# Kernel tuning notes

Hardware: AMD Instinct MI355X
Metric: run time of the kernel (lower is better)

Reference implementation:

```python
"""Hybrid bidirectional encoder trunk of DEPTH sandwich-normalised layers.

Each layer is one parallel-branch mixer sub-layer on the pre-normed input h:
  A: chunked multi-head gMLP spatial gating (full 128x128 position mixing per group)
  B: bidirectional chunked gated linear attention (GLA), one scan per direction
  C: differential attention with a shared T5 relative-position bias
All branch inputs come from ONE combined input projection. Each branch output is
multiplied by a SiLU gate path, projected to D_MODEL, merged by per-channel
sigmoid gates computed from h, and passed through one output projection. The
post-RMSNorm of that result is added to the residual stream.
Input x: (BATCH, SEQ, D_MODEL) float32. Output: (BATCH, SEQ, D_MODEL).
"""
import math
import jax
import jax.numpy as jnp
from jax import lax

D_MODEL = 2048
BATCH = 8
SEQ = 2048
DEPTH = 2

BRANCH_WIDTH = D_MODEL
N_BRANCH = 3
EPS = 1e-6
GMLP_CHUNK = 128
GMLP_GROUPS = 8
GMLP_GROUP_CH = BRANCH_WIDTH // GMLP_GROUPS
GLA_HEADS = 4
GLA_DK = (BRANCH_WIDTH // 2) // GLA_HEADS
GLA_DV = BRANCH_WIDTH // GLA_HEADS
GLA_RANK = 16
GLA_TAU = 16.0
GLA_CHUNK = 64
DIFF_HEADS = 8
DIFF_HEAD_DIM = BRANCH_WIDTH // (2 * DIFF_HEADS)
DIFF_V_DIM = 2 * DIFF_HEAD_DIM
ATTN_BLOCK = 128
REL_BUCKETS = 32
REL_MAX_DIST = 128
IN_SIZES = (BRANCH_WIDTH, BRANCH_WIDTH, BRANCH_WIDTH,
            GLA_HEADS * GLA_DK, GLA_HEADS * GLA_DK, GLA_HEADS * GLA_DV, BRANCH_WIDTH, 2 * GLA_RANK,
            2 * DIFF_HEADS * DIFF_HEAD_DIM, 2 * DIFF_HEADS * DIFF_HEAD_DIM, DIFF_HEADS * DIFF_V_DIM, BRANCH_WIDTH)
D_IN = sum(IN_SIZES)


def rms_norm(x, g):
    xf = x.astype(jnp.float32)
    y = xf * lax.rsqrt(jnp.mean(xf * xf, axis=-1, keepdims=True) + EPS)
    return (y * g.astype(jnp.float32)).astype(x.dtype)


def layer_norm(x, g, b):
    xf = x.astype(jnp.float32)
    mu = jnp.mean(xf, axis=-1, keepdims=True)
    var = jnp.mean(jnp.square(xf - mu), axis=-1, keepdims=True)
    y = (xf - mu) * lax.rsqrt(var + EPS)
    return (y * g.astype(jnp.float32) + b.astype(jnp.float32)).astype(x.dtype)


def t5_buckets(rel):
    """Bidirectional T5 bucketing of rel = key_pos - query_pos -> int32 in [0, REL_BUCKETS)."""
    nb = REL_BUCKETS // 2
    max_exact = nb // 2
    ret = jnp.where(rel > 0, nb, 0).astype(jnp.int32)
    n = jnp.abs(rel).astype(jnp.int32)
    nf = jnp.maximum(n, 1).astype(jnp.float32)
    large = max_exact + (jnp.log(nf / max_exact) / math.log(REL_MAX_DIST / max_exact)
                         * (nb - max_exact)).astype(jnp.int32)
    large = jnp.minimum(large, nb - 1)
    return ret + jnp.where(n < max_exact, n, large)


def gla_chunked(q, k, v, g):
    """One-direction gated linear attention (inclusive of the current position), chunked.
    q, k, g: (B, S, H, DK); v: (B, S, H, DV); g = per-channel log decay (<= 0).
    S_t = diag(exp(g_t)) S_{t-1} + k_t^T v_t ;  o_t = q_t S_t."""
    out_dtype = v.dtype
    b_, s_, h_, dk = q.shape
    dv = v.shape[-1]
    n_ch = s_ // GLA_CHUNK

    def to_chunks(t):
        return t.astype(jnp.float32).reshape(b_, n_ch, GLA_CHUNK, h_, t.shape[-1]).transpose(1, 0, 3, 2, 4)

    q, k, v, g = (to_chunks(t) for t in (q, k, v, g))
    cum = jnp.cumsum(g, axis=-2)
    ref = cum[..., GLA_CHUNK // 2 - 1:GLA_CHUNK // 2, :]
    last = cum[..., -1:, :]
    scores = jnp.einsum('nbhid,nbhjd->nbhij', q * jnp.exp(cum - ref), k * jnp.exp(ref - cum))
    lower_tri = jnp.tril(jnp.ones((GLA_CHUNK, GLA_CHUNK), dtype=bool))
    scores = jnp.where(lower_tri, scores, 0.0)
    o_intra = jnp.einsum('nbhij,nbhje->nbhie', scores, v)
    q_inter = q * jnp.exp(cum)
    k_state = k * jnp.exp(last - cum)
    chunk_decay = jnp.exp(last[..., 0, :])

    def step(state, xs):
        qn, kn, vn, dn = xs
        o = jnp.einsum('bhid,bhde->bhie', qn, state)
        state = dn[..., None] * state + jnp.einsum('bhid,bhie->bhde', kn, vn)
        return state, o

    state0 = jnp.zeros((b_, h_, dk, dv), jnp.float32)
    _, o_inter = lax.scan(step, state0, (q_inter, k_state, v, chunk_decay))
    o = (o_intra + o_inter).transpose(1, 0, 3, 2, 4).reshape(b_, s_, h_, dv)
    return o.astype(out_dtype)


def diff_attention(q, k, v, rel_bias, lam):
    """Bidirectional differential attention swept over 128-query blocks.
    q, k: (B, S, H, 2, d) (two maps per head); v: (B, S, H, 2d); rel_bias: (REL_BUCKETS, H).
    out = (softmax(q1 k1^T/sqrt(d) + bias) - lam * softmax(q2 k2^T/sqrt(d) + bias)) v"""
    b_, s_, h_, _, d = q.shape
    nb = s_ // ATTN_BLOCK
    qb = q.reshape(b_, nb, ATTN_BLOCK, h_, 2, d).transpose(1, 0, 2, 3, 4, 5)
    starts = jnp.arange(nb, dtype=jnp.int32) * ATTN_BLOCK
    k_pos = jnp.arange(s_, dtype=jnp.int32)
    scale = d ** -0.5

    def block(args):
        qblk, start = args
        q_pos = start + jnp.arange(ATTN_BLOCK, dtype=jnp.int32)
        bucket = t5_buckets(k_pos[None, :] - q_pos[:, None])
        bias = jnp.transpose(rel_bias[bucket], (2, 0, 1)).astype(jnp.float32)
        s = jnp.einsum('bqhcd,bkhcd->bhcqk', qblk, k).astype(jnp.float32) * scale + bias[None, :, None]
        p = jax.nn.softmax(s, axis=-1)
        a = p[:, :, 0] - lam * p[:, :, 1]
        return jnp.einsum('bhqk,bkhe->bqhe', a.astype(v.dtype), v)

    out = lax.map(block, (qb, starts))
    return out.transpose(1, 0, 2, 3, 4).reshape(b_, s_, h_, v.shape[-1])


def setup_inputs(seed: int = 0) -> dict:
    key = jax.random.key(seed)
    ks = jax.random.split(key, 18)
    f32 = jnp.float32
    L = DEPTH
    nrm = lambda k, shp: jax.random.normal(k, shp, f32)
    return {
        "x": nrm(ks[0], (BATCH, SEQ, D_MODEL)),
        "norm_pre": 1.0 + 0.02 * nrm(ks[1], (L, D_MODEL)),
        "w_in": nrm(ks[2], (L, D_MODEL, D_IN)) * D_MODEL ** -0.5,
        "gmlp_ln_g": 1.0 + 0.02 * nrm(ks[3], (L, BRANCH_WIDTH)),
        "gmlp_ln_b": 0.02 * nrm(ks[4], (L, BRANCH_WIDTH)),
        "gmlp_ws": nrm(ks[5], (L, GMLP_GROUPS, GMLP_CHUNK, GMLP_CHUNK)) * GMLP_CHUNK ** -0.5,
        "gmlp_bs": 1.0 + 0.1 * nrm(ks[6], (L, GMLP_GROUPS, GMLP_CHUNK)),
        "gla_wa2": nrm(ks[7], (L, 2, GLA_RANK, GLA_HEADS * GLA_DK)) * GLA_RANK ** -0.5,
        "gla_ba": 0.1 * nrm(ks[8], (L, 2, GLA_HEADS * GLA_DK)),
        "gla_norm": 1.0 + 0.02 * nrm(ks[9], (L, GLA_DV)),
        "diff_lambda": 0.1 * nrm(ks[10], (L, 4, DIFF_HEAD_DIM)),
        "diff_norm": 1.0 + 0.02 * nrm(ks[11], (L, DIFF_V_DIM)),
        "rel_bias": 0.3 * nrm(ks[12], (REL_BUCKETS, DIFF_HEADS)),
        "w_branch": nrm(ks[13], (L, N_BRANCH, BRANCH_WIDTH, D_MODEL)) * BRANCH_WIDTH ** -0.5,
        "w_merge": nrm(ks[14], (L, D_MODEL, N_BRANCH * D_MODEL)) * D_MODEL ** -0.5,
        "b_merge": 0.1 * nrm(ks[15], (L, N_BRANCH * D_MODEL)),
        "w_out": nrm(ks[16], (L, D_MODEL, D_MODEL)) * D_MODEL ** -0.5,
        "norm_post": 1.0 + 0.02 * nrm(ks[17], (L, D_MODEL)),
    }


def reference(x, norm_pre, w_in, gmlp_ln_g, gmlp_ln_b, gmlp_ws, gmlp_bs, gla_wa2, gla_ba, gla_norm,
              diff_lambda, diff_norm, rel_bias, w_branch, w_merge, b_merge, w_out, norm_post):
    B, S, _ = x.shape
    split_points = []
    acc = 0
    for size in IN_SIZES[:-1]:
        acc += size
        split_points.append(acc)
    rev = lambda t: jnp.flip(t, axis=1)

    for l in range(DEPTH):
        h = rms_norm(x, norm_pre[l])
        proj = jnp.einsum('bsd,de->bse', h, w_in[l])
        (a_u, a_v, a_z, b_q, b_k, b_v, b_z, b_lr,
         c_q, c_k, c_v, c_z) = jnp.split(proj, split_points, axis=-1)

        u = jax.nn.gelu(a_u)
        sv = layer_norm(jax.nn.gelu(a_v), gmlp_ln_g[l], gmlp_ln_b[l])
        sv = sv.reshape(B, S // GMLP_CHUNK, GMLP_CHUNK, GMLP_GROUPS, GMLP_GROUP_CH)
        sv = jnp.einsum('gpq,bnqgc->bnpgc', gmlp_ws[l], sv) + gmlp_bs[l].T[None, None, :, :, None]
        y_a = u * sv.reshape(B, S, BRANCH_WIDTH)

        q = b_q.reshape(B, S, GLA_HEADS, GLA_DK) * GLA_DK ** -0.5
        k = b_k.reshape(B, S, GLA_HEADS, GLA_DK)
        v = b_v.reshape(B, S, GLA_HEADS, GLA_DV)
        lr_f = b_lr[..., :GLA_RANK]
        lr_b = b_lr[..., GLA_RANK:]
        g_f = jax.nn.log_sigmoid((jnp.einsum('bsr,rk->bsk', lr_f, gla_wa2[l, 0]) + gla_ba[l, 0])
                                 .astype(jnp.float32)) / GLA_TAU
        g_b = jax.nn.log_sigmoid((jnp.einsum('bsr,rk->bsk', lr_b, gla_wa2[l, 1]) + gla_ba[l, 1])
                                 .astype(jnp.float32)) / GLA_TAU
        g_f = g_f.reshape(B, S, GLA_HEADS, GLA_DK)
        g_b = g_b.reshape(B, S, GLA_HEADS, GLA_DK)
        o_f = gla_chunked(q, k, v, g_f)
        o_b = rev(gla_chunked(rev(q), rev(k), rev(v), rev(g_b)))
        y_b = rms_norm(o_f + o_b, gla_norm[l]).reshape(B, S, GLA_HEADS * GLA_DV)

        lam_init = 0.8 - 0.6 * math.exp(-0.3 * l)
        lv = diff_lambda[l].astype(jnp.float32)
        lam = jnp.exp(jnp.sum(lv[0] * lv[1])) - jnp.exp(jnp.sum(lv[2] * lv[3])) + lam_init
        qc = c_q.reshape(B, S, DIFF_HEADS, 2, DIFF_HEAD_DIM)
        kc = c_k.reshape(B, S, DIFF_HEADS, 2, DIFF_HEAD_DIM)
        vc = c_v.reshape(B, S, DIFF_HEADS, DIFF_V_DIM)
        o_c = diff_attention(qc, kc, vc, rel_bias, lam)
        y_c = (rms_norm(o_c, diff_norm[l]) * (1.0 - lam_init)).reshape(B, S, DIFF_HEADS * DIFF_V_DIM)

        branches = jnp.stack([y_a * jax.nn.silu(a_z), y_b * jax.nn.silu(b_z), y_c * jax.nn.silu(c_z)], axis=2)
        proj_b = jnp.einsum('bsiw,iwd->bsid', branches, w_branch[l])
        gates = jax.nn.sigmoid(jnp.einsum('bsd,de->bse', h, w_merge[l]) + b_merge[l])
        gates = gates.reshape(B, S, N_BRANCH, D_MODEL)
        merged = jnp.sum(gates * proj_b, axis=2)
        out = jnp.einsum('bsd,de->bse', merged, w_out[l])
        x = x + rms_norm(out, norm_post[l])
    return x
```

## Files before the change

kernel.hip:

```cpp
#include <hip/hip_runtime.h>
#include <hip/hip_cooperative_groups.h>
#include <cstdio>
#include <cstdint>
namespace cg = cooperative_groups;

#ifndef MK_ONE_LAUNCH
#define MK_ONE_LAUNCH 1
#endif

#define LAS __attribute__((address_space(3)))
typedef unsigned short bf16_t;
typedef short bf16x8 __attribute__((ext_vector_type(8)));
typedef short s16x4 __attribute__((ext_vector_type(4)));
typedef float f32x4 __attribute__((ext_vector_type(4)));
typedef float f32x2 __attribute__((ext_vector_type(2)));
typedef float f32x16 __attribute__((ext_vector_type(16)));
typedef unsigned u32x4 __attribute__((ext_vector_type(4)));
typedef unsigned u32x2 __attribute__((ext_vector_type(2)));

constexpr int MT = 16384, DM = 2048, SEQ = 2048;
constexpr int NP = 20480, LDP = 20480 + 64, N1 = 20736;
constexpr int C_AU = 0, C_AV = 2048, C_AZ = 4096, C_BQ = 6144, C_BK = 7168, C_BV = 8192, C_BZ = 10240, C_CQ = 12288, C_CK = 14336, C_CV = 16384, C_CZ = 18432;
constexpr float EPS = 1e-6f;
constexpr int NTHR = 512;
// ... 416 lines not shown
  f32x16 pA0, pA1, pB0, pB1; float mnA, mnB, alA, alB; bf16x8 pa0, pa1, pa2, pa3; const int NT = seq / KVBLK;
  constexpr int SE = 0, SO = SDEPTH - 1;
  SLOAD(SE, 0); asm volatile("s_waitcnt vmcnt(0)" ::: "memory"); SWRITE(0, SE); __syncthreads();
  qkt(pA0, pA1, K_lds, Qs, qrow, r32, hi, 0 - q0w, tb_l, cL, cR); partialSM(pA0, pA1, m_reg, mnA, alA);
  SLOAD(SO, KVBLK); if constexpr (SDEPTH == 2) { if (2 < NT) SLOAD(SE, 2 * KVBLK); }
  SWAIT(); SWRITE(1, SO); __syncthreads();
  for (int j = 1; j + 1 < NT; j += 2) {
    SBAR(); qkt(pB0, pB1, (bf16_t*)((char*)K_lds + SHM_K), Qs, qrow, r32, hi, j * KVBLK - q0w, tb_l, cL, cR);
    SBAR(); SLOAD(SO, (j + SDEPTH) * KVBLK); SBAR();
    finishSM(pA0, pA1, alA, l_reg, pa0, pa1, pa2, pa3); SBAR();
    pv_d0(o, vb0, pa0, pa1, pa2, pa3); partialSM(pB0, pB1, m_reg, mnB, alB);
    LBAR(); SWAIT(); SWRITE(0, SE);
    RESC(alB); LBAR();
    SBAR(); qkt(pA0, pA1, K_lds, Qs, qrow, r32, hi, (j + 1) * KVBLK - q0w, tb_l, cL, cR);
    SBAR(); if (SDEPTH == 1 || j + 3 < NT) SLOAD(SE, (j + 1 + SDEPTH) * KVBLK); SBAR();
    finishSM(pB0, pB1, alB, l_reg, pa0, pa1, pa2, pa3); SBAR();
    pv_d0(o, vb0 + (int)SHM_V, pa0, pa1, pa2, pa3); partialSM(pA0, pA1, m_reg, mnA, alA);
    LBAR(); SWAIT(); SWRITE(1, SO);
    RESC(alA); LBAR();
  }
  SBAR(); qkt(pB0, pB1, (bf16_t*)((char*)K_lds + SHM_K), Qs, qrow, r32, hi, (NT - 1) * KVBLK - q0w, tb_l, cL, cR);
  finishSM(pA0, pA1, alA, l_reg, pa0, pa1, pa2, pa3); SBAR();
  pv_d0(o, vb0, pa0, pa1, pa2, pa3); partialSM(pB0, pB1, m_reg, mnB, alB);
  __syncthreads(); RESC(alB);
  finishSM(pB0, pB1, alB, l_reg, pa0, pa1, pa2, pa3); SBAR();
  pv_d0(o, vb0 + (int)SHM_V, pa0, pa1, pa2, pa3);
  if (hi == 0) li_l[r32] = l_reg; asm volatile("s_waitcnt lgkmcnt(0)" ::: "memory");
  float rli[16];
#pragma unroll
  for (int r = 0; r < 16; ++r) rli[r] = __builtin_amdgcn_rcpf(li_l[crow(r, hi)]);
  bf16_t* Ow = Ob + (long)(wid * QBLK) * LDO;
#pragma unroll
  for (int r = 0; r < 16; ++r) { int orow = crow(r, hi);
#pragma unroll
    for (int d0 = 0; d0 < 4; ++d0) Ow[(long)orow * LDO + d0 * 32 + r32] = f2bf(o[d0][r] * rli[r]); }
#undef SLOAD
#undef SWRITE
#undef SWAIT
#undef RESC
}
}

struct Ctx {
    Args a; char* lds; int tid, lane, wid, G, bx, vcu;
};

__device__ __forceinline__ int srccol(int nd, int mode) {
    if (mode == 0) return nd;
    return nd < 12288 ? nd : (nd < 20480 ? nd + 32 : (nd < 20512 ? nd - 20480 + 12288 : -1));
}
__device__ __forceinline__ void wconv_job(const Ctx& c, const float* __restrict__ src0, int ld, bf16_t* __restrict__ dst0, int nd, int mode, int nbatch) {
    float* tile = (float*)c.lds;
    int tz = 0; asm volatile("" : "+v"(tz));
    const int tid = c.tid + tz;
    const int ntn = nd / 256, ntb = ntn * 32, ntiles = ntb * nbatch;
    f32x4 v[8];
#define WC_LOAD(t) do { const int bi_ = (t) / ntb, tr_ = (t) - bi_ * ntb; const float* src = src0 + (size_t)bi_ * 2048 * ld; const int tn_ = tr_ % ntn, tk_ = tr_ / ntn; _Pragma("unroll") for (int it = 0; it < 8; ++it) { const int idx = it * NTHR + tid; const int kk = idx >> 6, nn4 = (idx & 63) * 4; \
        const int sc = srccol(tn_ * 256 + nn4, mode); v[it] = (f32x4){0.f, 0.f, 0.f, 0.f}; if (sc >= 0) v[it] = __builtin_nontemporal_load((const f32x4*)(src + (size_t)(tk_ * 64 + kk) * ld + sc)); } } while (0)
    int t = c.bx;
    if (t < ntiles) WC_LOAD(t);
    for (; t < ntiles; t += c.G) {
#pragma unroll
        for (int it = 0; it < 8; ++it) { const int idx = it * NTHR + tid; const int kk = idx >> 6, nn4 = (idx & 63) * 4; *(f32x4*)(tile + kk * 260 + nn4) = v[it]; }
        __syncthreads();
        if (t + c.G < ntiles) WC_LOAD(t + c.G);
        {
            const int bi = t / ntb, tr = t - bi * ntb; const int tn = tr % ntn, tk = tr / ntn;
            const int nn = tid >> 1, kh = tid & 1;
            bf16_t* dp = dst0 + (size_t)bi * nd * 2048 + (size_t)(tn * 256 + nn) * 2048 + tk * 64 + kh * 32;
#pragma unroll
            for (int q = 0; q < 4; ++q) {
                float x[8];
#pragma unroll
                for (int j = 0; j < 8; ++j) x[j] = tile[(kh * 32 + q * 8 + j) * 260 + nn];
                u32x4 w; w.x = cvt_pk_bf16(x[0], x[1]); w.y = cvt_pk_bf16(x[2], x[3]); w.z = cvt_pk_bf16(x[4], x[5]); w.w = cvt_pk_bf16(x[6], x[7]);
                *(u32x4*)(dp + q * 8) = w;
            }
        }
        __syncthreads();
    }
#undef WC_LOAD
}

__device__ __forceinline__ void row_pass(const Ctx& c, int mode, const float* gpre, const float* gpost) {
    const float* xin = (mode == 2) ? c.a.out : c.a.x;
    const bf16_t* outf = (const bf16_t*)(c.a.ws + WS_OUTF);
    bf16_t* H = (bf16_t*)(c.a.ws + WS_H);
    for (int row = c.bx * 8 + c.wid; row < MT; row += c.G * 8) {
        f32x4 xv[8];
        const size_t base = (size_t)row * DM;
#pragma unroll
        for (int it = 0; it < 8; ++it) xv[it] = __builtin_nontemporal_load((const f32x4*)(xin + base + it * 256 + c.lane * 4));
        if (mode != 0) {
            f32x4 ov[8]; float ss = 0.f;
#pragma unroll
            for (int it = 0; it < 8; ++it) { const u32x2 rw = __builtin_nontemporal_load((const u32x2*)(outf + base + it * 256 + c.lane * 4)); ov[it] = (f32x4){bflo(rw.x), bfhi(rw.x), bflo(rw.y), bfhi(rw.y)}; ss += ov[it][0] * ov[it][0] + ov[it][1] * ov[it][1] + ov[it][2] * ov[it][2] + ov[it][3] * ov[it][3]; }
            ss = wave_sum(ss); const float ri = rsqrtf(ss * (1.f / DM) + EPS);
#pragma unroll
            for (int it = 0; it < 8; ++it) { const f32x4 gp = *(const f32x4*)(gpost + it * 256 + c.lane * 4); xv[it] += ov[it] * ri * gp; __builtin_nontemporal_store(xv[it], (f32x4*)(c.a.out + base + it * 256 + c.lane * 4)); }
        }
        if (mode != 2) {
            float ss = 0.f;
#pragma unroll
            for (int it = 0; it < 8; ++it) ss += xv[it][0] * xv[it][0] + xv[it][1] * xv[it][1] + xv[it][2] * xv[it][2] + xv[it][3] * xv[it][3];
            ss = wave_sum(ss); const float ri = rsqrtf(ss * (1.f / DM) + EPS);
#pragma unroll
            for (int it = 0; it < 8; ++it) { const f32x4 g = *(const f32x4*)(gpre + it * 256 + c.lane * 4); const f32x4 hv = xv[it] * ri * g;
                u32x2 w; w.x = cvt_pk_bf16(hv[0], hv[1]); w.y = cvt_pk_bf16(hv[2], hv[3]); *(u32x2*)(H + base + it * 256 + c.lane * 4) = w; }
        }
    }
}

__device__ __forceinline__ void bias_table(const Ctx& c) {
    float* tb = (float*)(c.a.ws + WS_TB);
    for (int e = c.tid; e < 8 * 257; e += NTHR) {
        const int h = e / 257, idx = e % 257, rel = idx - 128;
        const int n = rel < 0 ? -rel : rel; const int ret = rel > 0 ? 16 : 0;
        const float nf = (float)(n > 1 ? n : 1);
        int large = 8 + (int)(logf(nf / 8.f) / 2.772588722239781f * 8.f);
        large = large < 15 ? large : 15;
        const int bucket = ret + (n < 8 ? n : large);
        tb[h * 260 + idx] = c.a.rel_bias[bucket * 8 + h] * (1.f / att::SCALE);
    }
}

constexpr int G_QA = 0, G_KB = 33792, G_KBT = 67584, G_VT = 104448, G_SC = 122880, G_LR = 132096, G_QS = 136192, G_ER = 140288, G_CC = 141312;
template <int OFF> __device__ __forceinline__ u32x4 lds_rd128(int addr) { u32x4 r; asm volatile("ds_read_b128 %0, %1 offset:%2" : "=&v"(r) : "v"(addr), "i"(OFF) : "memory"); return r; }
template <int OFF> __device__ __forceinline__ f32x4 lds_rdf(int addr) { f32x4 r; asm volatile("ds_read_b128 %0, %1 offset:%2" : "=&v"(r) : "v"(addr), "i"(OFF) : "memory"); return r; }
template <int OFF> __device__ __forceinline__ u32x2 lds_rd64(int addr) { u32x2 r; asm volatile("ds_read_b64 %0, %1 offset:%2" : "=&v"(r) : "v"(addr), "i"(OFF) : "memory"); return r; }
#define LWAIT() do { asm volatile("s_waitcnt lgkmcnt(0)" ::: "memory"); __builtin_amdgcn_sched_barrier(0); } while (0)
#define AS8(x) (*reinterpret_cast<const bf16x8*>(&(x)))
__device__ __forceinline__ bf16x8 pka_(u32x2 lo, u32x2 hi) { u32x4 w; w.x = lo.x; w.y = lo.y; w.z = hi.x; w.w = hi.y; return *reinterpret_cast<bf16x8*>(&w); }
#define PKA(l, h) pka_(l, h)
constexpr int A2_K0 = 0, A2_K1 = 17408, A2_V0 = 34816, A2_V1 = 71680, A2_TB = 108544;
__device__ __forceinline__ void attn2_item(const Ctx& c, int b, int h, int map, int qb) {
    char* lds = c.lds;
    const bf16_t* P = (const bf16_t*)(c.a.ws + WS_P);
    const bf16_t* Kh = P + (size_t)(b * SEQ) * LDP + C_CK + h * 256 + map * 128;
    const bf16_t* Vh = P + (size_t)(b * SEQ) * LDP + C_CV + h * 256;
    constexpr float SC = att::SCALE, C2 = att::SCALE * 1.4426950408889634f, THRR = att::THR / att::SCALE;
    int az = 0; asm volatile("" : "+v"(az));
    const int tid = c.tid + az, lane = tid & 63, w = c.wid, m16 = lane & 15, g4 = lane >> 4;
    const int q0w = qb * 128 + w * 16;
    float* tb_l = (float*)(lds + A2_TB);
    __syncthreads();
    if (tid < 257) {
        const int rel = tid - 128; const int n = rel < 0 ? -rel : rel; const int ret = rel > 0 ? 16 : 0;
        const float nf = (float)(n > 1 ? n : 1);
        int large = 8 + (int)(logf(nf / 8.f) / 2.772588722239781f * 8.f);
        large = large < 15 ? large : 15;
        const int bucket = ret + (n < 8 ? n : large);
        tb_l[tid] = c.a.rel_bias[bucket * 8 + h] * (1.f / SC);
    }
    const float cL = c.a.rel_bias[15 * 8 + h] * (1.f / SC), cR = c.a.rel_bias[31 * 8 + h] * (1.f / SC);
    bf16x8 qreg[4];
    {
        const bf16_t* Qw = P + (size_t)(b * SEQ + q0w + m16) * LDP + C_CQ + h * 256 + map * 128 + 8 * g4;
#pragma unroll
        for (int ks = 0; ks < 4; ++ks) qreg[ks] = *(const bf16x8*)(Qw + 32 * ks);
    }
    f32x4 o[16];
#pragma unroll
    for (int vt = 0; vt < 16; ++vt) o[vt] = (f32x4){0.f, 0.f, 0.f, 0.f};
    float m_reg = -1e30f, l_reg = 0.f;
    u32x4 sk[2][2]; unsigned sv[2][16];
#define A2_LOAD(sl, k0) do { _Pragma("unroll") for (int it = 0; it < 2; ++it) { const int v = it * NTHR + tid; sk[sl][it] = *(const u32x4*)(Kh + (size_t)((k0) + (v >> 4)) * LDP + (v & 15) * 8); } \
// ... 187 lines not shown
    LBAR();
    {
        const f32x2 s0 = *(const f32x2*)(lds + G_QS + (0 * 256 + 2 * dp) * 4), s1 = *(const f32x2*)(lds + G_QS + (1 * 256 + 2 * dp) * 4);
        const f32x2 s2 = *(const f32x2*)(lds + G_QS + (2 * 256 + 2 * dp) * 4), s3 = *(const f32x2*)(lds + G_QS + (3 * 256 + 2 * dp) * 4);
        const f32x2 ref = s0 + s1, last = ref + s2 + s3;
        f32x2 pre = (f32x2){0.f, 0.f};
        if (qr > 0) pre += s0; if (qr > 1) pre += s1; if (qr > 2) pre += s2;
#define LO2(x, y) (((x) & 0xffffu) | ((y) << 16))
#define HI2(x, y) (((x) >> 16) | ((y) & 0xffff0000u))
        const float er0 = __expf(ref.x), er1 = __expf(ref.y), cc0 = __expf(last.x - ref.x), cc1 = __expf(last.y - ref.y);
        unsigned char* gq = c.a.ws + WS_GQA + (size_t)ci * 32768; unsigned char* gk = c.a.ws + WS_GKT + (size_t)ci * 32768;
#pragma unroll
        for (int hf = 0; hf < 2; ++hf) {
            unsigned ks[8];
#pragma unroll
            for (int ii = 0; ii < 8; ++ii) {
                const int i = hf * 8 + ii;
                const float c0 = cl0[i] + pre.x, c1 = cl1[i] + pre.y;
                const float ea0 = __expf(c0 - ref.x), ea1 = __expf(c1 - ref.y), eb0 = __expf(ref.x - c0), eb1 = __expf(ref.y - c1);
                const float qa0 = bflo(rq[i]) * ea0, qa1 = bfhi(rq[i]) * ea1, kb0 = bflo(rk[i]) * eb0, kb1 = bfhi(rk[i]) * eb1;
                *(unsigned*)(lds + G_QA + (16 * qr + i) * 528 + dp * 4) = cvt_pk_bf16(qa0, qa1);
                *(unsigned*)(lds + G_KB + (16 * qr + i) * 528 + dp * 4) = cvt_pk_bf16(kb0, kb1);
                *(unsigned*)(gq + ((16 * qr + i) * 256 + 2 * dp) * 2) = cvt_pk_bf16(qa0 * er0, qa1 * er1);
                ks[ii] = cvt_pk_bf16(kb0 * cc0, kb1 * cc1);
            }
            u32x4 a0, b0;
            a0.x = LO2(ks[0], ks[1]); a0.y = LO2(ks[2], ks[3]); a0.z = LO2(ks[4], ks[5]); a0.w = LO2(ks[6], ks[7]);
            b0.x = HI2(ks[0], ks[1]); b0.y = HI2(ks[2], ks[3]); b0.z = HI2(ks[4], ks[5]); b0.w = HI2(ks[6], ks[7]);
            *(u32x4*)(gk + ((2 * dp) * 64 + 16 * qr + hf * 8) * 2) = a0;
            *(u32x4*)(gk + ((2 * dp + 1) * 64 + 16 * qr + hf * 8) * 2) = b0;
        }
#undef LO2
#undef HI2
        if (qr == 0) *(f32x2*)(lds + G_ER + 2 * dp * 4) = (f32x2){__expf(last.x), __expf(last.y)};
    }
    LBAR();
    {
        const int ln5 = OPQ(c.lane); const int m16 = ln5 & 15, g4 = ln5 >> 4;
#pragma unroll
        for (int s = 0; s < 2; ++s) {
            const int idx = 2 * w + s, ti = idx >> 2, tj = idx & 3;
            f32x4 cc = (f32x4){0.f, 0.f, 0.f, 0.f};
            if (tj <= ti) {
#pragma unroll
                for (int ks = 0; ks < 8; ++ks) {
                    const bf16x8 av = *(const bf16x8*)(lds + G_QA + (16 * ti + m16) * 528 + (32 * ks + 8 * g4) * 2);
                    const bf16x8 bv = *(const bf16x8*)(lds + G_KB + (16 * tj + m16) * 528 + (32 * ks + 8 * g4) * 2);
                    cc = __builtin_amdgcn_mfma_f32_16x16x32_bf16(av, bv, cc, 0, 0, 0);
                }
                if (ti == tj) {
#pragma unroll
                    for (int r = 0; r < 4; ++r) if (m16 > 4 * g4 + r) cc[r] = 0.f;
                }
            }
#pragma unroll
            for (int r = 0; r < 4; ++r) *(bf16_t*)(lds + G_SC + (16 * ti + 4 * g4 + r) * 144 + (16 * tj + m16) * 2) = f2bf(cc[r]);
        }
    }
    LBAR();
    {
        const int tc = OPQ(c.tid);
        *(u32x4*)(c.a.ws + WS_GSC + (size_t)ci * 8192 + tc * 16) = *(const u32x4*)(lds + G_SC + (tc >> 3) * 144 + (tc & 7) * 16);
        if (tc < 64) *(u32x4*)(c.a.ws + WS_GEC + (size_t)ci * 2048 + tc * 16) = *(const u32x4*)(lds + G_ER + tc * 16);
    }
}

__device__ __forceinline__ void gla_scan_item(const Ctx& c, int l, int b, int h, int dir, int dvs) {
    char* lds = c.lds;
    const bf16_t* P = (const bf16_t*)(c.a.ws + WS_P);
    bf16_t* og = (bf16_t*)(c.a.ws + WS_OG) + (size_t)dir * MT * DM;
    const int w = c.wid;
    const int ci0 = ((b * 4 + h) * 2 + dir) * 32;
    const int rstep = dir ? -LDP : LDP;
    f32x4 S[16];
#pragma unroll
    for (int t = 0; t < 16; ++t) S[t] = (f32x4){0.f, 0.f, 0.f, 0.f};
    u32x4 pq[4], pk[4], ps, pe; unsigned rv[8];
#define GS_LOAD(nn, tz) do { const int tc = c.tid + (tz); const size_t ci = (size_t)(ci0 + (nn)); \
        const unsigned char* gq = c.a.ws + WS_GQA + ci * 32768; const unsigned char* gk = c.a.ws + WS_GKT + ci * 32768; \
        _Pragma("unroll") for (int it = 0; it < 4; ++it) { pq[it] = *(const u32x4*)(gq + (it * NTHR + tc) * 16); pk[it] = *(const u32x4*)(gk + (it * NTHR + tc) * 16); } \
        ps = *(const u32x4*)(c.a.ws + WS_GSC + ci * 8192 + tc * 16); \
        pe = *(const u32x4*)(c.a.ws + WS_GEC + ci * 2048 + (tc & 63) * 16); \
        { const int ep = tc & 63, q8 = tc >> 6; const bf16_t* Pn = P + (size_t)GROW(nn, 0) * LDP; const int t0 = (C_BV + h * 512 + dvs * 128 + 2 * ep) + 8 * q8 * rstep; \
          _Pragma("unroll") for (int x = 0; x < 8; ++x) rv[x] = __builtin_nontemporal_load((const unsigned*)(Pn + (t0 + x * rstep))); } } while (0)
    { int tz = 0; asm volatile("" : "+v"(tz)); GS_LOAD(0, tz); }
    for (int n = 0; n < 32; ++n) {
        int oz = 0; asm volatile("" : "+v"(oz));
        const int tc = c.tid + oz;
        LBAR();
        {
#pragma unroll
            for (int it = 0; it < 4; ++it) { const int v = it * NTHR + tc;
                *(u32x4*)(lds + G_QA + (v >> 5) * 528 + (v & 31) * 16) = pq[it];
                *(u32x4*)(lds + G_KBT + (v >> 3) * 144 + (v & 7) * 16) = pk[it]; }
            *(u32x4*)(lds + G_SC + (tc >> 3) * 144 + (tc & 7) * 16) = ps;
            if (tc < 64) *(u32x4*)(lds + G_ER + tc * 16) = pe;
            const int ep = tc & 63, q8 = tc >> 6;
#define LO2(x, y) (((x) & 0xffffu) | ((y) << 16))
#define HI2(x, y) (((x) >> 16) | ((y) & 0xffff0000u))
            u32x4 v0, v1;
            v0.x = LO2(rv[0], rv[1]); v0.y = LO2(rv[2], rv[3]); v0.z = LO2(rv[4], rv[5]); v0.w = LO2(rv[6], rv[7]);
            v1.x = HI2(rv[0], rv[1]); v1.y = HI2(rv[2], rv[3]); v1.z = HI2(rv[4], rv[5]); v1.w = HI2(rv[6], rv[7]);
            *(u32x4*)(lds + G_VT + (2 * ep) * 144 + q8 * 16) = v0; *(u32x4*)(lds + G_VT + (2 * ep + 1) * 144 + q8 * 16) = v1;
#undef LO2
#undef HI2
        }
        LBAR();
        { const int nn = (n + 1 < 32) ? n + 1 : 31; GS_LOAD(nn, oz); }
        __builtin_amdgcn_sched_barrier(0);
        const int ln = OPQ(c.lane); const int m16 = ln & 15, g4 = ln >> 4;
        const int bA = (int)(uintptr_t)(lds + G_QA) + m16 * 528 + g4 * 8;
        const int bSC = (int)(uintptr_t)(lds + G_SC) + m16 * 144 + g4 * 16;
        const int bKT = (int)(uintptr_t)(lds + G_KBT) + m16 * 144 + g4 * 16;
        const int bF = (int)(uintptr_t)(lds + G_ER) + g4 * 16;
        const int bVT = (int)(uintptr_t)(lds + G_VT) + (16 * w + m16) * 144 + g4 * 16;
        f32x4 o[4];
#pragma unroll
        for (int ti = 0; ti < 4; ++ti) o[ti] = (f32x4){0.f, 0.f, 0.f, 0.f};
#define Q6(ks) do { \
        const u32x2 l0 = lds_rd64<0 * 8448 + (ks) * 64>(bA), h0 = lds_rd64<0 * 8448 + (ks) * 64 + 32>(bA), l1 = lds_rd64<1 * 8448 + (ks) * 64>(bA), h1 = lds_rd64<1 * 8448 + (ks) * 64 + 32>(bA); \
        const u32x2 l2 = lds_rd64<2 * 8448 + (ks) * 64>(bA), h2 = lds_rd64<2 * 8448 + (ks) * 64 + 32>(bA), l3 = lds_rd64<3 * 8448 + (ks) * 64>(bA), h3 = lds_rd64<3 * 8448 + (ks) * 64 + 32>(bA); \
        const u32x2 m0 = lds_rd64<0 * 8448 + (ks) * 64 + 64>(bA), n0 = lds_rd64<0 * 8448 + (ks) * 64 + 96>(bA), m1 = lds_rd64<1 * 8448 + (ks) * 64 + 64>(bA), n1 = lds_rd64<1 * 8448 + (ks) * 64 + 96>(bA); \
        const u32x2 m2 = lds_rd64<2 * 8448 + (ks) * 64 + 64>(bA), n2 = lds_rd64<2 * 8448 + (ks) * 64 + 96>(bA), m3 = lds_rd64<3 * 8448 + (ks) * 64 + 64>(bA), n3 = lds_rd64<3 * 8448 + (ks) * 64 + 96>(bA); \
        u32x4 bw0, bw1; bw0.x = cvt_pk_bf16(S[2 * (ks)][0], S[2 * (ks)][1]); bw0.y = cvt_pk_bf16(S[2 * (ks)][2], S[2 * (ks)][3]); \
        bw0.z = cvt_pk_bf16(S[2 * (ks) + 1][0], S[2 * (ks) + 1][1]); bw0.w = cvt_pk_bf16(S[2 * (ks) + 1][2], S[2 * (ks) + 1][3]); \
        bw1.x = cvt_pk_bf16(S[2 * (ks) + 2][0], S[2 * (ks) + 2][1]); bw1.y = cvt_pk_bf16(S[2 * (ks) + 2][2], S[2 * (ks) + 2][3]); \
        bw1.z = cvt_pk_bf16(S[2 * (ks) + 3][0], S[2 * (ks) + 3][1]); bw1.w = cvt_pk_bf16(S[2 * (ks) + 3][2], S[2 * (ks) + 3][3]); \
        LWAIT(); \
        o[0] = __builtin_amdgcn_mfma_f32_16x16x32_bf16(PKA(l0, h0), AS8(bw0), o[0], 0, 0, 0); o[1] = __builtin_amdgcn_mfma_f32_16x16x32_bf16(PKA(l1, h1), AS8(bw0), o[1], 0, 0, 0); \
        o[2] = __builtin_amdgcn_mfma_f32_16x16x32_bf16(PKA(l2, h2), AS8(bw0), o[2], 0, 0, 0); o[3] = __builtin_amdgcn_mfma_f32_16x16x32_bf16(PKA(l3, h3), AS8(bw0), o[3], 0, 0, 0); \
        o[0] = __builtin_amdgcn_mfma_f32_16x16x32_bf16(PKA(m0, n0), AS8(bw1), o[0], 0, 0, 0); o[1] = __builtin_amdgcn_mfma_f32_16x16x32_bf16(PKA(m1, n1), AS8(bw1), o[1], 0, 0, 0); \
        o[2] = __builtin_amdgcn_mfma_f32_16x16x32_bf16(PKA(m2, n2), AS8(bw1), o[2], 0, 0, 0); o[3] = __builtin_amdgcn_mfma_f32_16x16x32_bf16(PKA(m3, n3), AS8(bw1), o[3], 0, 0, 0); } while (0)
        Q6(0); Q6(2); Q6(4); Q6(6);
#undef Q6
        {
            const u32x4 vb0 = lds_rd128<0>(bVT), vb1 = lds_rd128<64>(bVT);
            const u32x4 s00 = lds_rd128<0 * 2304>(bSC), s01 = lds_rd128<0 * 2304 + 64>(bSC), s10 = lds_rd128<1 * 2304>(bSC), s11 = lds_rd128<1 * 2304 + 64>(bSC);
            const u32x4 s20 = lds_rd128<2 * 2304>(bSC), s21 = lds_rd128<2 * 2304 + 64>(bSC), s30 = lds_rd128<3 * 2304>(bSC), s31 = lds_rd128<3 * 2304 + 64>(bSC);
            LWAIT();
            o[0] = __builtin_amdgcn_mfma_f32_16x16x32_bf16(AS8(s00), AS8(vb0), o[0], 0, 0, 0); o[1] = __builtin_amdgcn_mfma_f32_16x16x32_bf16(AS8(s10), AS8(vb0), o[1], 0, 0, 0);
            o[2] = __builtin_amdgcn_mfma_f32_16x16x32_bf16(AS8(s20), AS8(vb0), o[2], 0, 0, 0); o[3] = __builtin_amdgcn_mfma_f32_16x16x32_bf16(AS8(s30), AS8(vb0), o[3], 0, 0, 0);
            o[0] = __builtin_amdgcn_mfma_f32_16x16x32_bf16(AS8(s01), AS8(vb1), o[0], 0, 0, 0); o[1] = __builtin_amdgcn_mfma_f32_16x16x32_bf16(AS8(s11), AS8(vb1), o[1], 0, 0, 0);
            o[2] = __builtin_amdgcn_mfma_f32_16x16x32_bf16(AS8(s21), AS8(vb1), o[2], 0, 0, 0); o[3] = __builtin_amdgcn_mfma_f32_16x16x32_bf16(AS8(s31), AS8(vb1), o[3], 0, 0, 0);
#define G8(t0) do { \
            const u32x4 k00 = lds_rd128<((t0) + 0) * 2304>(bKT), k01 = lds_rd128<((t0) + 0) * 2304 + 64>(bKT), k10 = lds_rd128<((t0) + 1) * 2304>(bKT), k11 = lds_rd128<((t0) + 1) * 2304 + 64>(bKT); \
            const u32x4 k20 = lds_rd128<((t0) + 2) * 2304>(bKT), k21 = lds_rd128<((t0) + 2) * 2304 + 64>(bKT), k30 = lds_rd128<((t0) + 3) * 2304>(bKT), k31 = lds_rd128<((t0) + 3) * 2304 + 64>(bKT); \
            const f32x4 c0 = lds_rdf<((t0) + 0) * 64>(bF), c1 = lds_rdf<((t0) + 1) * 64>(bF), c2 = lds_rdf<((t0) + 2) * 64>(bF), c3 = lds_rdf<((t0) + 3) * 64>(bF); \
            LWAIT(); \
            S[(t0) + 0] *= c0; S[(t0) + 1] *= c1; S[(t0) + 2] *= c2; S[(t0) + 3] *= c3; \
            S[(t0) + 0] = __builtin_amdgcn_mfma_f32_16x16x32_bf16(AS8(k00), AS8(vb0), S[(t0) + 0], 0, 0, 0); S[(t0) + 1] = __builtin_amdgcn_mfma_f32_16x16x32_bf16(AS8(k10), AS8(vb0), S[(t0) + 1], 0, 0, 0); \
            S[(t0) + 2] = __builtin_amdgcn_mfma_f32_16x16x32_bf16(AS8(k20), AS8(vb0), S[(t0) + 2], 0, 0, 0); S[(t0) + 3] = __builtin_amdgcn_mfma_f32_16x16x32_bf16(AS8(k30), AS8(vb0), S[(t0) + 3], 0, 0, 0); \
            S[(t0) + 0] = __builtin_amdgcn_mfma_f32_16x16x32_bf16(AS8(k01), AS8(vb1), S[(t0) + 0], 0, 0, 0); S[(t0) + 1] = __builtin_amdgcn_mfma_f32_16x16x32_bf16(AS8(k11), AS8(vb1), S[(t0) + 1], 0, 0, 0); \
            S[(t0) + 2] = __builtin_amdgcn_mfma_f32_16x16x32_bf16(AS8(k21), AS8(vb1), S[(t0) + 2], 0, 0, 0); S[(t0) + 3] = __builtin_amdgcn_mfma_f32_16x16x32_bf16(AS8(k31), AS8(vb1), S[(t0) + 3], 0, 0, 0); \
            } while (0)
            G8(0); G8(4);
#pragma unroll
            for (int ti = 0; ti < 4; ++ti) {
#pragma unroll
                for (int r = 0; r < 4; ++r) {
                    const int i = 16 * ti + 4 * g4 + r;
                    __builtin_nontemporal_store(f2bf(o[ti][r]), og + (size_t)GROW(n, i) * DM + h * 512 + dvs * 128 + 16 * w + m16);
                }
            }
            G8(8); G8(12);
#undef G8
        }
    }
    LBAR();
#undef GS_LOAD
}
#undef GROW
#undef OPQ

constexpr int M_WS = 0, M_SV = 34816, M_MU = 34816 + 65536, M_RS = M_MU + 512;
__device__ __forceinline__ void gmlp_item(const Ctx& c, int l, int b, int n, int g) {
    char* lds = c.lds;
    const bf16_t* P = (const bf16_t*)(c.a.ws + WS_P);
    const float* stats = (const float*)(c.a.ws + WS_ST);
    bf16_t* br0 = (bf16_t*)(c.a.ws + WS_BR);
    int gz = 0; asm volatile("" : "+v"(gz));
    const int tid = c.tid + gz, lane = tid & 63, w = c.wid;
    const int T0 = b * SEQ + n * 128;
    __syncthreads();
    if (tid < 128) {
        const float* sp = stats + (size_t)(T0 + tid) * 64; float s = 0.f, q = 0.f;
#pragma unroll
        for (int x = 0; x < 16; ++x) { const f32x4 t = *(const f32x4*)(sp + 4 * x); s += t[0] + t[2]; q += t[1] + t[3]; }
        const float mu = s * (1.f / 2048.f); const float var = fmaxf(q * (1.f / 2048.f) - mu * mu, 0.f);
        *(float*)(lds + M_MU + tid * 4) = mu; *(float*)(lds + M_RS + tid * 4) = rsqrtf(var + EPS);
    }
    {
        const float* wp = c.a.gws + ((size_t)(l * 8 + g) * 128) * 128;
#pragma unroll
        for (int it = 0; it < 8; ++it) { const int e = (it * NTHR + tid) * 4; const int p = e >> 7, q = e & 127;
            const f32x4 t = *(const f32x4*)(wp + e); u32x2 wv; wv.x = cvt_pk_bf16(t[0], t[1]); wv.y = cvt_pk_bf16(t[2], t[3]);
            *(u32x2*)(lds + M_WS + p * 272 + q * 2) = wv; }
    }
    __syncthreads();
    {
        const int c8 = (tid & 15) * 8;
#pragma unroll
        for (int it = 0; it < 8; ++it) {
            const int q = (tid >> 4) + 32 * (it & 3), ch = it >> 2; const int cabs = g * 256 + ch * 128 + c8;
            const u32x4 raw = __builtin_nontemporal_load((const u32x4*)(P + (size_t)(T0 + q) * LDP + C_AV + cabs));
            const float mu = *(const float*)(lds + M_MU + q * 4), rs = *(const float*)(lds + M_RS + q * 4);
            const f32x4 g0 = *(const f32x4*)(c.a.ln_g + l * 2048 + cabs), g1 = *(const f32x4*)(c.a.ln_g + l * 2048 + cabs + 4);
            const f32x4 b0 = *(const f32x4*)(c.a.ln_b + l * 2048 + cabs), b1 = *(const f32x4*)(c.a.ln_b + l * 2048 + cabs + 4);
            float v[8] = {bflo(raw.x), bfhi(raw.x), bflo(raw.y), bfhi(raw.y), bflo(raw.z), bfhi(raw.z), bflo(raw.w), bfhi(raw.w)};
#pragma unroll
            for (int j = 0; j < 4; ++j) { v[j] = (v[j] - mu) * rs * g0[j] + b0[j]; v[4 + j] = (v[4 + j] - mu) * rs * g1[j] + b1[j]; }
            u32x4 wv; wv.x = cvt_pk_bf16(v[0], v[1]); wv.y = cvt_pk_bf16(v[2], v[3]); wv.z = cvt_pk_bf16(v[4], v[5]); wv.w = cvt_pk_bf16(v[6], v[7]);
            *(u32x4*)(lds + M_SV + (ch * 2 + (q >> 6)) * 16384 + att::v_st(q & 63, c8)) = wv;
        }
    }
    __syncthreads();
    const int pb = w & 3, ch = w >> 2, r32 = lane & 31, hi = lane >> 5;
    f32x16 o[4] = {};
#pragma unroll
    for (int qt = 0; qt < 2; ++qt) {
        bf16x8 pa[4];
#pragma unroll
        for (int ks = 0; ks < 4; ++ks) pa[ks] = *(const bf16x8*)(lds + M_WS + (32 * pb + r32) * 272 + (64 * qt + 16 * ks + 8 * hi) * 2);
        const int vb = (int)(uintptr_t)(lds + M_SV + (ch * 2 + qt) * 16384) + att::v_rd_base(lane);
        att::pv_d0(o, vb, pa[0], pa[1], pa[2], pa[3]);
    }
    __syncthreads();
    {
        float* slab = (float*)(lds + w * 16896);
#pragma unroll
        for (int r = 0; r < 16; ++r)
#pragma unroll
            for (int d0 = 0; d0 < 4; ++d0) slab[att::crow(r, hi) * 132 + 32 * d0 + r32] = o[d0][r];
#pragma unroll
        for (int it = 0; it < 8; ++it) {
            const int row = it * 4 + (lane >> 4), c8 = (lane & 15) * 8;
            const int p = 32 * pb + row; const size_t tok = (size_t)(T0 + p); const int cabs = g * 256 + ch * 128 + c8;
            const f32x4 x0 = *(const f32x4*)(slab + row * 132 + c8), x1 = *(const f32x4*)(slab + row * 132 + c8 + 4);
            const u32x4 ur = __builtin_nontemporal_load((const u32x4*)(P + tok * LDP + C_AU + cabs)), zr = __builtin_nontemporal_load((const u32x4*)(P + tok * LDP + C_AZ + cabs));
            const float bsv = c.a.gbs[(size_t)(l * 8 + g) * 128 + p];
            float v[8];
            v[0] = (x0[0] + bsv) * bflo(ur.x) * bflo(zr.x); v[1] = (x0[1] + bsv) * bfhi(ur.x) * bfhi(zr.x);
            v[2] = (x0[2] + bsv) * bflo(ur.y) * bflo(zr.y); v[3] = (x0[3] + bsv) * bfhi(ur.y) * bfhi(zr.y);
            v[4] = (x1[0] + bsv) * bflo(ur.z) * bflo(zr.z); v[5] = (x1[1] + bsv) * bfhi(ur.z) * bfhi(zr.z);
            v[6] = (x1[2] + bsv) * bflo(ur.w) * bflo(zr.w); v[7] = (x1[3] + bsv) * bfhi(ur.w) * bfhi(zr.w);
// ... 80 lines not shown
        __builtin_amdgcn_s_sleep(1);
        if ((++sp & 255u) == 0u) { if (xb_ld(&bar[XB_TMO])) break; if (sp > XB_SPIN_CAP) { atomicAdd(&bar[XB_TMO], 1u); break; } }
    }
    nloc = mine > 0u ? mine : 1u; nx = cnt > 0u ? cnt : 1u;
}
__device__ __forceinline__ void xcd_barrier(const XcdBarrier& b, const bool t0) {
    asm volatile("s_waitcnt vmcnt(0)" ::: "memory");
    __syncthreads();
    if (t0) {
        unsigned* bar = b.bar;
        __builtin_amdgcn_s_waitcnt(0);
        unsigned nloc = b.st[0], nx = b.st[1];
        if (nloc == 0u) { xcd_barrier_complete(bar, b.x, nloc, nx); b.st[0] = nloc; b.st[1] = nx; }
        const unsigned old = xb_add(&bar[XB_XSUB(b.x)], 1u);
        const unsigned gen = old / nloc;
        if (old + 1u == (gen + 1u) * nloc) {
            __builtin_amdgcn_fence(__ATOMIC_RELEASE, "agent");
            asm volatile("s_waitcnt vmcnt(0)" ::: "memory");
            const unsigned og = xb_add(&bar[XB_TOP], 1u);
            const unsigned tg = og / nx;
            if (og + 1u == (tg + 1u) * nx) xb_add(&bar[XB_TOPGEN], 1u);
            else XB_SPIN(xb_ld(&bar[XB_TOPGEN]) == tg, bar);
            __builtin_amdgcn_fence(__ATOMIC_ACQUIRE, "agent");
            xb_add(&bar[XB_XGEN(b.x)], 1u);
            asm volatile("s_waitcnt vmcnt(0)" ::: "memory");
        } else {
            XB_SPIN(xb_ld(&bar[XB_XGEN(b.x)]) == gen, bar);
            __builtin_amdgcn_fence(__ATOMIC_ACQUIRE, "agent");
            asm volatile("s_waitcnt vmcnt(0)" ::: "memory");
        }
    }
    __syncthreads();
}

__global__ void __launch_bounds__(NTHR, 2) mk_fwd(Args a) {
    extern __shared__ __attribute__((aligned(16))) unsigned char shm[];
    Ctx c; c.a = a; c.lds = (char*)shm;
    const int wid_s = __builtin_amdgcn_readfirstlane((int)threadIdx.x >> 6);
    LAS unsigned char* ldsl = (LAS unsigned char*)shm;
    XcdBarrier xb;
    { volatile LAS unsigned* st = (volatile LAS unsigned*)(ldsl + 147456);
      const bool t0 = (wid_s == 0) && (__builtin_amdgcn_mbcnt_hi(~0u, __builtin_amdgcn_mbcnt_lo(~0u, 0u)) == 0u);
      if (t0) { st[0] = 0u; st[1] = 0u; }
      __syncthreads();
      xb.bar = (unsigned*)(a.ws + WS_BAR); xb.x = xb_xcc_id(); xb.st = st;
      if (t0) st[2] = xb_add(&xb.bar[XB_XCNT(xb.x)], 1u); }
    int vcu_x = -1;
    for (int ph = a.ph_lo; ph < a.ph_hi; ++ph) {
        if (ph > a.ph_lo) {
            if (ph == a.ph_lo + 1) {
                if (a.ph_hi > 1000) cg::this_grid().sync();
                xcd_barrier(xb, (wid_s == 0) && (__builtin_amdgcn_mbcnt_hi(~0u, __builtin_amdgcn_mbcnt_lo(~0u, 0u)) == 0u));
                volatile LAS unsigned* st = (volatile LAS unsigned*)(ldsl + 147456);
                if ((wid_s == 0) && (__builtin_amdgcn_mbcnt_hi(~0u, __builtin_amdgcn_mbcnt_lo(~0u, 0u)) == 0u)) {
                    unsigned pre = 0u, tot = 0u;
#pragma unroll
                    for (unsigned jx = 0; jx < 16; ++jx) { const unsigned cn = xb_ld(&xb.bar[XB_XCNT(jx)]); pre += (jx < xb.x) ? cn : 0u; tot += cn; }
                    st[3] = (tot == gridDim.x) ? pre + st[2] : blockIdx.x;
                }
                __syncthreads();
                vcu_x = __builtin_amdgcn_readfirstlane((int)st[3]);
            }
            else xcd_barrier(xb, (wid_s == 0) && (__builtin_amdgcn_mbcnt_hi(~0u, __builtin_amdgcn_mbcnt_lo(~0u, 0u)) == 0u));
        }
        { int vz = 0, sz = 0; asm volatile("" : "+v"(vz)); asm volatile("" : "+s"(sz));
          c.tid = wid_s * 64 + (int)__builtin_amdgcn_mbcnt_hi(~0u, __builtin_amdgcn_mbcnt_lo(~0u, 0u)) + vz; c.lane = c.tid & 63; c.wid = __builtin_amdgcn_readfirstlane(c.tid >> 6);
          { typedef __attribute__((address_space(1))) unsigned char gu8; gu8* wsp = (gu8*)a.ws; asm volatile("" : "+s"(wsp)); c.a.ws = (unsigned char*)wsp; }
          c.G = gridDim.x; c.bx = (int)blockIdx.x + sz; c.vcu = (vcu_x >= 0) ? vcu_x + sz : ((c.G % 8 == 0) ? (c.bx % 8) * (c.G / 8) + c.bx / 8 : c.bx); }
        unsigned char* const ws = c.a.ws;
        const int l = ph / 7, sp = ph % 7;
        if (ph == 14) { row_pass(c, 2, nullptr, a.norm_post + DM); continue; }
        if (sp == 0) {
            if (l == 0) { if (c.bx == 0) bias_table(c); row_pass(c, 0, a.norm_pre, nullptr); }
            else row_pass(c, 1, a.norm_pre + DM, a.norm_post);
            wconv_job(c, a.w_in + (size_t)l * 2048 * 20512, 20512, (bf16_t*)(ws + WS_W), N1, 1, 1);
        } else if (sp == 1) {
            pg8::Gemm g{(const bf16_t*)(ws + WS_H), (const bf16_t*)(ws + WS_W), MT, NP, DM};
            pg8::StaticOrder S; S.init(MT, NP, c.G, c.bx);
            pg8::Epi1 E{(bf16_t*)(ws + WS_P), (float*)(ws + WS_LR), (float*)(ws + WS_ST)};
#ifndef NO_G1
            pg8::gemm_phase<pg8::Epi1>(ldsl, g, S, E, c.tid);
#endif
        } else if (sp == 2) {
            for (int q = 0; ; ++q) {
                const int item = c.vcu + (q >> 3) * c.G; if (item >= 256) break;
                const int b = item >> 5, nb = item & 31, hd = q & 7;
                if (hd == 0) gla_lr_block(c, b, nb);
                gla_pre_item(c, l, b, hd >> 1, hd & 1, (hd & 1) ? 31 - nb : nb);
            }
        } else if (sp == 3) {
#ifndef NO_GLA
            for (int it = c.vcu; it < 256; it += c.G) gla_scan_item(c, l, it >> 5, (it >> 3) & 3, (it >> 2) & 1, it & 3);
#endif
#ifndef NO_ATT
            for (int it = c.vcu; it < 2048; it += c.G) attn2_item(c, it >> 8, (it >> 5) & 7, (it >> 4) & 1, it & 15);
#endif
#ifndef NO_GMLP
            for (int it = c.vcu; it < 1024; it += c.G) gmlp_item(c, l, it >> 7, (it >> 3) & 15, it & 7);
#endif
            __syncthreads();
            wconv_job(c, a.w_merge + (size_t)l * 2048 * 6144, 6144, (bf16_t*)(ws + WS_WM), 6144, 0, 1);
            wconv_job(c, a.w_branch + (size_t)(l * 3) * 2048 * 2048, 2048, (bf16_t*)(ws + WS_WB), 2048, 0, 3);
            wconv_job(c, a.w_out + (size_t)l * 2048 * 2048, 2048, (bf16_t*)(ws + WS_WO), 2048, 0, 1);
        } else if (sp == 4) {
            combine_phase(c, l);
        } else if (sp == 5) {
            pg8::StaticOrder S; S.init(MT, DM, c.G, c.bx);
            for (int i = 0; i < 3; ++i) {
                { pg8::Gemm g{(const bf16_t*)(ws + WS_H), (const bf16_t*)(ws + WS_WM) + (size_t)i * 2048 * 2048, MT, DM, DM};
                  pg8::EpiGate E{(bf16_t*)(ws + WS_GATE) + (size_t)i * MT * DM, a.b_merge + l * 6144 + i * 2048};
#ifndef NO_G4A
                  pg8::gemm_phase<pg8::EpiGate>(ldsl, g, S, E, c.tid);
#endif
 }
                { pg8::Gemm g{(const bf16_t*)(ws + WS_BR) + (size_t)i * MT * DM, (const bf16_t*)(ws + WS_WB) + (size_t)i * 2048 * 2048, MT, DM, DM};
                  pg8::EpiBranch E{(const bf16_t*)(ws + WS_GATE) + (size_t)i * MT * DM, (const bf16_t*)(ws + WS_MF) + (size_t)(i > 0 ? i - 1 : 0) * MT * DM, (i < 2) ? (bf16_t*)(ws + WS_MF) + (size_t)i * MT * DM : (bf16_t*)(ws + WS_MB), i};
#ifndef NO_G4B
                  pg8::gemm_phase<pg8::EpiBranch>(ldsl, g, S, E, c.tid);
#endif
 }
            }
        } else {
            pg8::Gemm g{(const bf16_t*)(ws + WS_MB), (const bf16_t*)(ws + WS_WO), MT, DM, DM};
            pg8::StaticOrder S; S.init(MT, DM, c.G, c.bx);
            pg8::EpiBf16Out E{(bf16_t*)(ws + WS_OUTF), DM};
#ifndef NO_G5
            pg8::gemm_phase<pg8::EpiBf16Out>(ldsl, g, S, E, c.tid);
#endif
        }
    }
}


#ifdef TESTK
__global__ void __launch_bounds__(NTHR, 2) tk(const bf16_t* A, const bf16_t* Bt, float* C) {
    extern __shared__ __attribute__((aligned(16))) unsigned char shm[];
    pg8::Gemm g{A, Bt, MT, DM, DM};
    pg8::StaticOrder S; S.init(MT, DM, gridDim.x, blockIdx.x);
    pg8::EpiF32 E{C, DM};
    pg8::gemm_phase<pg8::EpiF32>((LAS unsigned char*)shm, g, S, E, threadIdx.x);
}
#endif
extern "C" void kernel_launch(void* const* d_in, const int* in_sizes, int n_in, void* d_out, int out_size, void* d_ws, size_t ws_size, hipStream_t stream) {
    static int grid = 0;
    if (grid == 0) {
        if (n_in != 18 || out_size != MT * DM || ws_size < WS_END) { fprintf(stderr, "kernel_launch: unexpected shapes (n_in %d out %d ws %zu need %zu)\n", n_in, out_size, ws_size, (size_t)WS_END); grid = -1; return; }
        if (hipFuncSetAttribute((const void*)mk_fwd, hipFuncAttributeMaxDynamicSharedMemorySize, LDS_BYTES) != hipSuccess) { fprintf(stderr, "kernel_launch: hipFuncSetAttribute failed\n"); grid = -1; return; }
        int dev = 0, cus = 0, per_cu = 0;
        hipGetDevice(&dev); hipDeviceGetAttribute(&cus, hipDeviceAttributeMultiprocessorCount, dev);
        hipOccupancyMaxActiveBlocksPerMultiprocessor(&per_cu, (const void*)mk_fwd, NTHR, LDS_BYTES);
        (void)hipGetLastError();
        if (per_cu < 1) per_cu = 1;
        grid = cus;
    }
    if (grid < 0) return;
    (void)hipMemsetAsync((char*)d_ws + WS_BAR, 0, 16384, stream);
    Args a{};
    a.x = (const float*)d_in[0]; a.norm_pre = (const float*)d_in[1]; a.w_in = (const float*)d_in[2]; a.ln_g = (const float*)d_in[3]; a.ln_b = (const float*)d_in[4];
    a.gws = (const float*)d_in[5]; a.gbs = (const float*)d_in[6]; a.wa2 = (const float*)d_in[7]; a.ba = (const float*)d_in[8]; a.gla_norm = (const float*)d_in[9];
    a.dlam = (const float*)d_in[10]; a.dnorm = (const float*)d_in[11]; a.rel_bias = (const float*)d_in[12]; a.w_branch = (const float*)d_in[13]; a.w_merge = (const float*)d_in[14];
    a.b_merge = (const float*)d_in[15]; a.w_out = (const float*)d_in[16]; a.norm_post = (const float*)d_in[17];
    a.out = (float*)d_out; a.ws = (unsigned char*)d_ws;
#if MK_ONE_LAUNCH
    a.ph_lo = 0; a.ph_hi = 15;
    void* args[] = {&a};
    hipError_t e = hipLaunchCooperativeKernel((const void*)mk_fwd, dim3(grid), dim3(NTHR), args, LDS_BYTES, stream);
    if (e != hipSuccess) fprintf(stderr, "cooperative launch failed: %s (grid %d)\n", hipGetErrorString(e), grid);
#else
    for (int ph = 0; ph < 15; ++ph) {
        a.ph_lo = ph; a.ph_hi = ph + 1;
        hipLaunchKernelGGL(mk_fwd, dim3(grid), dim3(NTHR), LDS_BYTES, stream, a);
    }
#endif
}
```

Measured before the change: 6.702 ms.

## Interleave weight conversion tiles with GLA preprocessing phase

The fp32-to-bf16 transposed conversion of the merge, branch and output weights moves out of the end of the scan/attention phase into the GLA preprocessing phase. There it runs one tile per work item, interleaved with gla_pre_item, and a tail loop finishes any leftover tiles. This is meant to hide the conversion's memory traffic behind the lighter preprocessing work and shorten the heavy phase 3. Separately, the GLA scan's value loads and output stores change from nontemporal to ordinary accesses, so those values may stay in cache.

```diff
diff --git a/kernel.hip b/kernel.hip
--- a/kernel.hip
+++ b/kernel.hip
@@ -522,6 +522,36 @@
 #undef WC_LOAD
 }
 
+__device__ __forceinline__ void wconv_super(const Ctx& c, int l, int u) {
+    float* tile = (float*)c.lds;
+    int tz = 0; asm volatile("" : "+v"(tz));
+    const int tid = c.tid + tz;
+    const float* src; bf16_t* dst; int ld, ntn, t;
+    if (u < 768) { src = c.a.w_merge + (size_t)l * 2048 * 6144; ld = 6144; ntn = 24; t = u; dst = (bf16_t*)(c.a.ws + WS_WM); }
+    else if (u < 1536) { const int bi = (u - 768) >> 8; src = c.a.w_branch + (size_t)(l * 3 + bi) * 2048 * 2048; ld = 2048; ntn = 8; t = (u - 768) & 255; dst = (bf16_t*)(c.a.ws + WS_WB) + (size_t)bi * 2048 * 2048; }
+    else { src = c.a.w_out + (size_t)l * 2048 * 2048; ld = 2048; ntn = 8; t = u - 1536; dst = (bf16_t*)(c.a.ws + WS_WO); }
+    const int tn = t % ntn, tk = t / ntn;
+    f32x4 v[8];
+#pragma unroll
+    for (int it = 0; it < 8; ++it) { const int idx = it * NTHR + tid; const int kk = idx >> 6, nn4 = (idx & 63) * 4; v[it] = __builtin_nontemporal_load((const f32x4*)(src + (size_t)(tk * 64 + kk) * ld + tn * 256 + nn4)); }
+#pragma unroll
+    for (int it = 0; it < 8; ++it) { const int idx = it * NTHR + tid; const int kk = idx >> 6, nn4 = (idx & 63) * 4; *(f32x4*)(tile + kk * 260 + nn4) = v[it]; }
+    __syncthreads();
+    {
+        const int nn = tid >> 1, kh = tid & 1;
+        bf16_t* dp = dst + (size_t)(tn * 256 + nn) * 2048 + tk * 64 + kh * 32;
+#pragma unroll
+        for (int q = 0; q < 4; ++q) {
+            float x[8];
+#pragma unroll
+            for (int j = 0; j < 8; ++j) x[j] = tile[(kh * 32 + q * 8 + j) * 260 + nn];
+            u32x4 w; w.x = cvt_pk_bf16(x[0], x[1]); w.y = cvt_pk_bf16(x[2], x[3]); w.z = cvt_pk_bf16(x[4], x[5]); w.w = cvt_pk_bf16(x[6], x[7]);
+            *(u32x4*)(dp + q * 8) = w;
+        }
+    }
+    __syncthreads();
+}
+
 __device__ __forceinline__ void row_pass(const Ctx& c, int mode, const float* gpre, const float* gpost) {
     const float* xin = (mode == 2) ? c.a.out : c.a.x;
     const bf16_t* outf = (const bf16_t*)(c.a.ws + WS_OUTF);
@@ -875,7 +905,7 @@
         ps = *(const u32x4*)(c.a.ws + WS_GSC + ci * 8192 + tc * 16); \
         pe = *(const u32x4*)(c.a.ws + WS_GEC + ci * 2048 + (tc & 63) * 16); \
         { const int ep = tc & 63, q8 = tc >> 6; const bf16_t* Pn = P + (size_t)GROW(nn, 0) * LDP; const int t0 = (C_BV + h * 512 + dvs * 128 + 2 * ep) + 8 * q8 * rstep; \
-          _Pragma("unroll") for (int x = 0; x < 8; ++x) rv[x] = __builtin_nontemporal_load((const unsigned*)(Pn + (t0 + x * rstep))); } } while (0)
+          _Pragma("unroll") for (int x = 0; x < 8; ++x) rv[x] = *(const unsigned*)(Pn + (t0 + x * rstep)); } } while (0)
     { int tz = 0; asm volatile("" : "+v"(tz)); GS_LOAD(0, tz); }
     for (int n = 0; n < 32; ++n) {
         int oz = 0; asm volatile("" : "+v"(oz));
@@ -952,7 +982,7 @@
 #pragma unroll
                 for (int r = 0; r < 4; ++r) {
                     const int i = 16 * ti + 4 * g4 + r;
-                    __builtin_nontemporal_store(f2bf(o[ti][r]), og + (size_t)GROW(n, i) * DM + h * 512 + dvs * 128 + 16 * w + m16);
+                    og[(size_t)GROW(n, i) * DM + h * 512 + dvs * 128 + 16 * w + m16] = f2bf(o[ti][r]);
                 }
             }
             G8(8); G8(12);
@@ -1199,12 +1229,15 @@
             pg8::gemm_phase<pg8::Epi1>(ldsl, g, S, E, c.tid);
 #endif
         } else if (sp == 2) {
+            int nq = 0;
             for (int q = 0; ; ++q) {
                 const int item = c.vcu + (q >> 3) * c.G; if (item >= 256) break;
                 const int b = item >> 5, nb = item & 31, hd = q & 7;
                 if (hd == 0) gla_lr_block(c, b, nb);
                 gla_pre_item(c, l, b, hd >> 1, hd & 1, (hd & 1) ? 31 - nb : nb);
+                { const int u = c.vcu + q * c.G; if (u < 1792) wconv_super(c, l, u); nq = q + 1; }
             }
+            for (int k = nq; c.vcu + k * c.G < 1792; ++k) wconv_super(c, l, c.vcu + k * c.G);
         } else if (sp == 3) {
 #ifndef NO_GLA
             for (int it = c.vcu; it < 256; it += c.G) gla_scan_item(c, l, it >> 5, (it >> 3) & 3, (it >> 2) & 1, it & 3);
@@ -1215,10 +1248,6 @@
 #ifndef NO_GMLP
             for (int it = c.vcu; it < 1024; it += c.G) gmlp_item(c, l, it >> 7, (it >> 3) & 15, it & 7);
 #endif
-            __syncthreads();
-            wconv_job(c, a.w_merge + (size_t)l * 2048 * 6144, 6144, (bf16_t*)(ws + WS_WM), 6144, 0, 1);
-            wconv_job(c, a.w_branch + (size_t)(l * 3) * 2048 * 2048, 2048, (bf16_t*)(ws + WS_WB), 2048, 0, 3);
-            wconv_job(c, a.w_out + (size_t)l * 2048 * 2048, 2048, (bf16_t*)(ws + WS_WO), 2048, 0, 1);
         } else if (sp == 4) {
             combine_phase(c, l);
         } else if (sp == 5) {
```

Result: no change. 6.663 ms, median of 2 (-0.6%).
